# Kernel optimization log

Hardware: AMD Instinct MI355X
Metric: run time of the kernel (lower is better)

Reference implementation:

```python
import math
import jax, jax.numpy as jnp
from jax import lax
import numpy as np

D_MODEL = 2048
BATCH = 4
SEQ = 8192
DEPTH = 4

GRID_W = 64
CTX_LEN = 256
NORM_EPS = 1e-6
N_MOD = 6
HEAD_DIM = 128
N_Q_HEADS = D_MODEL // 256
N_KV_HEADS = 2
GQA_GROUP = N_Q_HEADS // N_KV_HEADS
ATTN_WIDTH = N_Q_HEADS * HEAD_DIM
KV_WIDTH = N_KV_HEADS * HEAD_DIM
ATTN_SCALE = HEAD_DIM ** -0.5
Q_BLOCK = 128
ROPE_AXIS_DIM = HEAD_DIM // 2
ROPE_BASE = 10000.0
CONV_WIDTH = D_MODEL // 2
CONV_K = 3
SSM_GROUP = 16
SSM_WIDTH = 3 * D_MODEL // 8
SSM_GROUPS = SSM_WIDTH // SSM_GROUP
SSM_STATE = 64
SSM_RE_MAX = -1e-4
N_BRANCH = 3
D_FF = 4 * D_MODEL
PROJ_WIDTHS = (CONV_WIDTH, CONV_WIDTH, CONV_WIDTH, SSM_WIDTH, ATTN_WIDTH, KV_WIDTH, KV_WIDTH, N_BRANCH * D_MODEL)
IN_WIDTH = sum(PROJ_WIDTHS)


def rms_norm(x, g):
    xf = x.astype(jnp.float32)
    y = xf * lax.rsqrt(jnp.mean(xf * xf, axis=-1, keepdims=True) + NORM_EPS)
    return (y * g.astype(jnp.float32)).astype(x.dtype)


def modulate(h, shift, scale):
    return h * (1 + scale) + shift


def split_proj(p):
    offs = np.cumsum(PROJ_WIDTHS)[:-1].tolist()
    return jnp.split(p, offs, axis=-1)


def axial_rope_tables(n, dtype):
    rows = n // GRID_W
    row = jnp.repeat(jnp.arange(rows), GRID_W)
    col = jnp.tile(jnp.arange(GRID_W), rows)
    half = ROPE_AXIS_DIM // 2
    inv_freq = ROPE_BASE ** (-jnp.arange(half, dtype=jnp.float32) / half)
    ang_r = row.astype(jnp.float32)[:, None] * inv_freq
    ang_c = col.astype(jnp.float32)[:, None] * inv_freq
    return (jnp.cos(ang_r).astype(dtype), jnp.sin(ang_r).astype(dtype),
            jnp.cos(ang_c).astype(dtype), jnp.sin(ang_c).astype(dtype))


def rotate_half_rope(x, cos, sin):
    x1, x2 = jnp.split(x, 2, axis=-1)
    cos = cos[None, :, None, :]
    sin = sin[None, :, None, :]
    return jnp.concatenate([x1 * cos - x2 * sin, x2 * cos + x1 * sin], axis=-1)


def apply_axial_rope(x, tables):
    cos_r, sin_r, cos_c, sin_c = tables
    x_row, x_col = jnp.split(x, 2, axis=-1)
    return jnp.concatenate([rotate_half_rope(x_row, cos_r, sin_r), rotate_half_rope(x_col, cos_c, sin_c)], axis=-1)


def gqa_attend(q, k, v):
    b, lq = q.shape[:2]
    qg = q.reshape(b, lq, N_KV_HEADS, GQA_GROUP, HEAD_DIM)
    s = jnp.einsum('bqhgd,bkhd->bhgqk', qg, k).astype(jnp.float32) * ATTN_SCALE
    p = jax.nn.softmax(s, axis=-1).astype(v.dtype)
    o = jnp.einsum('bhgqk,bkhd->bqhgd', p, v)
    return o.reshape(b, lq, ATTN_WIDTH)


def blocked_attention(q, k, v):
    b, n = q.shape[:2]
    nblk = n // Q_BLOCK
    qb = jnp.moveaxis(q.reshape(b, nblk, Q_BLOCK, N_Q_HEADS, HEAD_DIM), 1, 0)
    o = lax.map(lambda qq: gqa_attend(qq, k, v), qb)
    return jnp.moveaxis(o, 0, 1).reshape(b, n, ATTN_WIDTH)


def dwconv3_centred(u, w):
    n = u.shape[1]
    up = jnp.pad(u, ((0, 0), (1, 1), (0, 0)))
    return up[:, :n] * w[0] + up[:, 1:n + 1] * w[1] + up[:, 2:] * w[2]


def short_conv_branch(gate_b, gate_c, v, conv_w, w_conv_out):
    return (gate_b * dwconv3_centred(gate_c * v, conv_w)) @ w_conv_out


def ssm_discretise(lam_re, lam_im, log_dt, b_re, b_im):
    lam_re = jnp.minimum(lam_re.astype(jnp.float32), SSM_RE_MAX)
    lam_im = lam_im.astype(jnp.float32)
    dt = jnp.exp(log_dt.astype(jnp.float32))[:, None]
    mag = jnp.exp(lam_re * dt)
    ab_re = mag * jnp.cos(lam_im * dt)
    ab_im = mag * jnp.sin(lam_im * dt)
    nr = ab_re - 1
    den = lam_re * lam_re + lam_im * lam_im
    f_re = (nr * lam_re + ab_im * lam_im) / den
    f_im = (ab_im * lam_re - nr * lam_im) / den
    b_re = b_re.astype(jnp.float32)
    b_im = b_im.astype(jnp.float32)
    bb_re = f_re[..., None] * b_re - f_im[..., None] * b_im
    bb_im = f_re[..., None] * b_im + f_im[..., None] * b_re
    return ab_re, ab_im, bb_re, bb_im


def complex_linear_combine(e1, e2):
    a1r, a1i, b1r, b1i = e1
    a2r, a2i, b2r, b2i = e2
    return (a2r * a1r - a2i * a1i, a2r * a1i + a2i * a1r,
            a2r * b1r - a2i * b1i + b2r, a2r * b1i + a2i * b1r + b2i)


def ssm_states(u, disc, h0):
    ab_re, ab_im, bb_re, bb_im = disc
    bu_re = jnp.einsum('blgp,gnp->blgn', u, bb_re)
    bu_im = jnp.einsum('blgp,gnp->blgn', u, bb_im)
    if h0 is not None:
        h_re, h_im = h0
        bu_re = bu_re.at[:, 0].add(ab_re * h_re - ab_im * h_im)
        bu_im = bu_im.at[:, 0].add(ab_re * h_im + ab_im * h_re)
    l = u.shape[1]
    a_re = jnp.broadcast_to(ab_re, (1, l) + ab_re.shape)
    a_im = jnp.broadcast_to(ab_im, (1, l) + ab_im.shape)
    _, _, h_re, h_im = lax.associative_scan(complex_linear_combine, (a_re, a_im, bu_re, bu_im), axis=1)
    return h_re, h_im


def ssm_readout(h_re, h_im, c_re, c_im):
    return jnp.einsum('blgn,gpn->blgp', h_re, c_re) - jnp.einsum('blgn,gpn->blgp', h_im, c_im)


def glu_out(y, w_glu):
    a, g = jnp.split(jax.nn.gelu(y) @ w_glu, 2, axis=-1)
    return a * jax.nn.sigmoid(g)


def ssm_branch(u_x, u_c, lam_re, lam_im, log_dt, b_re, b_im, c_re, c_im, d_skip, w_glu, need_ctx):
    dtype = u_x.dtype
    bx, n, _ = u_x.shape
    bc, m, _ = u_c.shape
    ux = u_x.astype(jnp.float32).reshape(bx, n, SSM_GROUPS, SSM_GROUP)
    uc = u_c.astype(jnp.float32).reshape(bc, m, SSM_GROUPS, SSM_GROUP)
    dsk = d_skip.astype(jnp.float32).reshape(SSM_GROUPS, SSM_GROUP)
    y_x = dsk * ux
    y_c = dsk * uc if need_ctx else None
    for d in range(2):
        disc = ssm_discretise(lam_re[d], lam_im[d], log_dt[d], b_re[d], b_im[d])
        cr = c_re[d].astype(jnp.float32)
        ci = c_im[d].astype(jnp.float32)
        sx = ux if d == 0 else jnp.flip(ux, axis=1)
        sc = uc if d == 0 else jnp.flip(uc, axis=1)
        hc_re, hc_im = ssm_states(sc, disc, None)
        hx_re, hx_im = ssm_states(sx, disc, (hc_re[:, -1], hc_im[:, -1]))
        yx = ssm_readout(hx_re, hx_im, cr, ci)
        y_x = y_x + (yx if d == 0 else jnp.flip(yx, axis=1))
        if need_ctx:
            yc = ssm_readout(hc_re, hc_im, cr, ci)
            y_c = y_c + (yc if d == 0 else jnp.flip(yc, axis=1))
    out_x = glu_out(y_x.reshape(bx, n, SSM_WIDTH).astype(dtype), w_glu)
    out_c = glu_out(y_c.reshape(bc, m, SSM_WIDTH).astype(dtype), w_glu) if need_ctx else None
    return out_x, out_c


def gated_merge(y_conv, y_ssm, y_attn, gate_logits, w_out):
    g = jax.nn.sigmoid(gate_logits.astype(jnp.float32)).astype(y_conv.dtype)
    g_conv, g_ssm, g_attn = jnp.split(g, N_BRANCH, axis=-1)
    return (g_conv * y_conv + g_ssm * y_ssm + g_attn * y_attn) @ w_out


def hybrid_mixer(hx, hc, w_in, conv_w, w_conv_out, lam_re, lam_im, log_dt, b_re, b_im, c_re, c_im,
                 d_skip, w_glu, q_gain, k_gain, w_attn_out, w_out, rope, need_ctx):
    bx, n, _ = hx.shape
    bc, m, _ = hc.shape
    xa_b, xa_c, xa_v, xs_u, xq, xk, xv, xg = split_proj(hx @ w_in)
    ca_b, ca_c, ca_v, cs_u, cq, ck, cv, cg = split_proj(hc @ w_in)
    ya_x = short_conv_branch(xa_b, xa_c, xa_v, conv_w, w_conv_out)
    ys_x, ys_c = ssm_branch(xs_u, cs_u, lam_re, lam_im, log_dt, b_re, b_im, c_re, c_im, d_skip, w_glu, need_ctx)
    q_x = apply_axial_rope(rms_norm(xq.reshape(bx, n, N_Q_HEADS, HEAD_DIM), q_gain), rope)
    k_x = apply_axial_rope(rms_norm(xk.reshape(bx, n, N_KV_HEADS, HEAD_DIM), k_gain), rope)
    v_x = xv.reshape(bx, n, N_KV_HEADS, HEAD_DIM)
    k_c = rms_norm(ck.reshape(bc, m, N_KV_HEADS, HEAD_DIM), k_gain)
    v_c = cv.reshape(bc, m, N_KV_HEADS, HEAD_DIM)
    k_all = jnp.concatenate([k_c, k_x], axis=1)
    v_all = jnp.concatenate([v_c, v_x], axis=1)
    yc_x = blocked_attention(q_x, k_all, v_all) @ w_attn_out
    out_x = gated_merge(ya_x, ys_x, yc_x, xg, w_out)
    if not need_ctx:
        return out_x, None
    ya_c = short_conv_branch(ca_b, ca_c, ca_v, conv_w, w_conv_out)
    q_c = rms_norm(cq.reshape(bc, m, N_Q_HEADS, HEAD_DIM), q_gain)
    yc_c = gqa_attend(q_c, k_c, v_c) @ w_attn_out
    out_c = gated_merge(ya_c, ys_c, yc_c, cg, w_out)
    return out_x, out_c


def sq_relu_mlp(h, w_up, w_down):
    return jnp.square(jax.nn.relu(h @ w_up)) @ w_down


def setup_inputs(seed: int = 0) -> dict:
    key = jax.random.key(seed)
    ks = jax.random.split(key, 32)
    f32 = jnp.float32

    def nrm(k, shape, s):
        return jax.random.normal(k, shape, f32) * s

    g_shape = (DEPTH, SSM_GROUPS, SSM_STATE)
    n_idx = jnp.arange(SSM_STATE, dtype=f32)
    return {
        "x": nrm(ks[0], (BATCH, SEQ, D_MODEL), 1.0),
        "c": nrm(ks[1], (BATCH, D_MODEL), 1.0),
        "ctx": nrm(ks[2], (BATCH, CTX_LEN, D_MODEL), 1.0),
        "c_ctx": nrm(ks[3], (D_MODEL,), 1.0),
        "w_mod": nrm(ks[4], (DEPTH, D_MODEL, N_MOD * D_MODEL), 0.5 * D_MODEL ** -0.5),
        "b_mod": nrm(ks[5], (DEPTH, N_MOD * D_MODEL), 0.02),
        "g_pre_mix": 1.0 + nrm(ks[6], (DEPTH, D_MODEL), 0.05),
        "g_post_mix": 1.0 + nrm(ks[7], (DEPTH, D_MODEL), 0.05),
        "g_pre_mlp": 1.0 + nrm(ks[8], (DEPTH, D_MODEL), 0.05),
        "g_post_mlp": 1.0 + nrm(ks[9], (DEPTH, D_MODEL), 0.05),
        "w_in": nrm(ks[10], (DEPTH, D_MODEL, IN_WIDTH), D_MODEL ** -0.5),
        "conv_w": nrm(ks[11], (DEPTH, CONV_K, CONV_WIDTH), CONV_K ** -0.5),
        "w_conv_out": nrm(ks[12], (DEPTH, CONV_WIDTH, D_MODEL), CONV_WIDTH ** -0.5),
        "ssm_lam_re": -0.5 + nrm(ks[13], (DEPTH, 2, SSM_GROUPS, SSM_STATE), 0.01),
# ... rest of the reference not shown
```

## Files before the change

kernel.hip:

```cpp
#include <hip/hip_runtime.h>
#include <cstdio>
#include <cstdint>
#include <cmath>

#ifndef MK_PER_PHASE
#define MK_PER_PHASE 0
#endif

#define LAS __attribute__((address_space(3)))
#define GAS __attribute__((address_space(1)))
typedef unsigned short bf16_t;
typedef short bf16x8 __attribute__((ext_vector_type(8)));
typedef short s16x4 __attribute__((ext_vector_type(4)));
typedef float f32x2 __attribute__((ext_vector_type(2)));
typedef float f32x4 __attribute__((ext_vector_type(4)));
typedef float f32x16 __attribute__((ext_vector_type(16)));
typedef unsigned u32x2 __attribute__((ext_vector_type(2)));
typedef unsigned u32x4 __attribute__((ext_vector_type(4)));
typedef GAS unsigned gu32;

constexpr int D = 2048, NBATCH = 4, SEQ = 8192, CTXL = 256, DEPTH = 4;
constexpr int ML = NBATCH * SEQ, MC = NBATCH * CTXL, M = ML + MC;
constexpr int NIN = 11520, FF = 8192, NMOD = 6 * D;
constexpr int C_AB = 0, C_AC = 1024, C_AV = 2048, C_SU = 3072, C_Q = 3840, C_K = 4864, C_V = 5120, C_GC = 5376, C_GS = 7424, C_GA = 9472;
constexpr int C_O = C_AC, C_Y = C_SU;
constexpr int SG = 48, SGR = 1280, SGV = 1056;
constexpr float NORM_EPS = 1e-6f;

constexpr size_t MiB = 1u << 20;
constexpr size_t WS_CTL = 0, CTL_ZERO_BYTES = 1 * MiB;
constexpr size_t WS_MOD = 1 * MiB;
constexpr size_t WS_ROPE = 2 * MiB;
constexpr size_t WS_ETAB = 3 * MiB;
constexpr size_t WS_BB = 10 * MiB;
constexpr size_t WS_MT = 13 * MiB;
constexpr size_t WS_CTXR = 25 * MiB;
constexpr size_t WS_WIN = 33 * MiB, WS_WCO = 78 * MiB, WS_WGLU = 82 * MiB, WS_WAO = 88 * MiB, WS_WOUT = 92 * MiB, WS_WUP = 100 * MiB, WS_WDN = 132 * MiB;
constexpr size_t WS_W1 = 164 * MiB, WS_W3 = 176 * MiB;
constexpr size_t WS_XN = 212 * MiB, WS_MX = 344 * MiB, WS_ASSM = 476 * MiB, WS_S = 566 * MiB, WS_P = 626 * MiB;
constexpr size_t WS_END = WS_P + (size_t)M * NIN * 2 + MiB;
constexpr size_t WS_UP = WS_P;
static_assert((size_t)M * FF * 2 <= (size_t)M * NIN * 2, "UP overlay");
constexpr int CW_BAR = 4096;

constexpr int LDS_BYTES = 147456, MISC_OFF = LDS_BYTES - 256;

#define RLX_AGENT __ATOMIC_RELAXED, __HIP_MEMORY_SCOPE_AGENT
#define LDS_WAIT() asm volatile("s_waitcnt lgkmcnt(0)" ::: "memory")
__device__ __forceinline__ unsigned cvt_pk_bf16(float lo, float hi) { unsigned r; asm volatile("v_cvt_pk_bf16_f32 %0, %1, %2" : "=v"(r) : "v"(lo), "v"(hi)); return r; }
__device__ __forceinline__ float bf_lo(unsigned w) { return __uint_as_float(w << 16); }
__device__ __forceinline__ float bf_hi(unsigned w) { return __uint_as_float(w & 0xffff0000u); }
__device__ __forceinline__ float wave_sum(float v) {
#pragma unroll
    for (int o = 1; o < 64; o <<= 1) v += __shfl_xor(v, o);
    return v;
// ... 55 lines not shown
            asm volatile("s_waitcnt vmcnt(0)" ::: "memory");
        } else {
            XB_SPIN(xb_ld(&bar[XB_XGEN(b.x)]) == gen, bar);
            __builtin_amdgcn_fence(__ATOMIC_ACQUIRE, "agent");
            asm volatile("s_waitcnt vmcnt(0)" ::: "memory");
        }
    }
    __syncthreads();
}

namespace pg8 {
constexpr int BM = 256, BK = 64, HALF = 128, HTB = HALF * BK * 2, STAGE_BYTES = 8 * HTB, NXCD = 8, WGM = 8;
__host__ __device__ __forceinline__ int lds_byte(int r, int c) { const int st = (r >> 4) * 2 + (c >> 5), rr = r & 15, cc = c & 31, ob = rr * 64 + cc * 2; return st * 1024 + (ob ^ (((ob >> 9) & 1) << 5)); }
__host__ __device__ __forceinline__ void stage_rc(int b, int& R, int& C) { const int st = b / 1024, sb = b % 1024, swz = sb ^ (((sb >> 9) & 1) << 5); R = (st >> 1) * 16 + swz / 64; C = (st & 1) * 32 + (swz % 64) / 2; }
__host__ __device__ __forceinline__ int perm32(int rho) { const int n = rho >> 4, i = rho & 15; return 8 * (i >> 2) + 4 * n + (i & 3); }
struct Unit { int pm, pn; };
struct Gemm { const bf16_t* A; const bf16_t* Bt; int lda, ldb, K; };
struct StaticOrder {
    int nM, nN, nwg, G, c;
    __device__ void init(int M_, int N_, int G_, int c_) { nM = M_ / BM; nN = N_ / BM; nwg = nM * nN; G = G_; c = c_; }
    __device__ bool next(int i, Unit& u) const {
        const long L = (long)i * G + c; if (L >= nwg) return false;
        int wgid = (int)L; { const int q = nwg / NXCD, r = nwg % NXCD, xcd = wgid % NXCD, off = wgid / NXCD; wgid = (xcd < r ? xcd * (q + 1) : r * (q + 1) + (xcd - r) * q) + off; }
        const int nig = WGM * nN, gid = wgid / nig, fm = gid * WGM, gsz = (nM - fm) < WGM ? (nM - fm) : WGM;
        u.pm = fm + ((wgid % nig) % gsz); u.pn = (wgid % nig) / gsz; return true;
    }
};
struct GroupOrder {
    int nj, nunits, G, c;
    __device__ void init(int nj_, int G_, int c_) { nj = nj_; nunits = SG * 5 * nj_; G = G_; c = c_; }
    __device__ bool next(int i, Unit& u) const {
        const int L = i * G + c; if (L >= nunits) return false;
        u.pm = L / nj; u.pn = (u.pm / 5) * nj + (L % nj); return true;
    }
};

template <class Epi, class Sched>
__device__ __forceinline__ void gemm_phase(LAS unsigned char* lds, const Gemm g, const Sched& S, const Epi& E) {
    int tid_ = threadIdx.x; asm volatile("" : "+v"(tid_));
    const int tid = tid_, wid = __builtin_amdgcn_readfirstlane(tid >> 6), lane = tid & 63, wr = wid >> 2, wc = wid & 3, fr = lane & 15, fq = lane >> 4;
    const int nt = g.K / BK;
    unsigned voffA[2], voffB[2];
#pragma unroll
    for (int i = 0; i < 2; ++i) { int R, C; stage_rc(tid * 16 + i * 8192, R, C); const int Rb = Epi::PERM ? ((R & ~31) + perm32(R & 31)) : R;
        voffA[i] = (unsigned)(R * g.lda + C) * 2u; voffB[i] = (unsigned)(Rb * g.ldb + C) * 2u; }
    const size_t kstep = (size_t)(BK * 2);
    const size_t hA = (size_t)HALF * g.lda * 2, hB = (size_t)HALF * g.ldb * 2, tA = 2 * hA, tB = 2 * hB;
    const unsigned ldsw = (unsigned)wid * 1024u;
    const int aoff = lds_byte(wr * 64 + fr, fq * 8), boff = lds_byte(wc * 32 + fr, fq * 8);
#define PG8_SA(b, h) (((b) * 2 + (h)) * HTB)
#define PG8_SB(b, h) ((4 + (b) * 2 + (h)) * HTB)
#define PG8_STAGE(bufoff, gbase, voff) do { _Pragma("unroll") for (int _i = 0; _i < 2; ++_i) \
        __builtin_amdgcn_global_load_lds((const unsigned*)((const char*)(gbase) + (voff)[_i]), (LAS unsigned*)(lds + (bufoff) + ldsw + _i * 8192), 16, 0, 0); } while (0)
#define PG8_LDA(dst, b, h) do { _Pragma("unroll") for (int m = 0; m < 4; ++m) _Pragma("unroll") for (int k = 0; k < 2; ++k) dst[m][k] = *(const LAS bf16x8*)(lds + PG8_SA(b, h) + aoff + m * 2048 + k * 1024); } while (0)
#define PG8_LDB(dst, b, h) do { _Pragma("unroll") for (int n = 0; n < 2; ++n) _Pragma("unroll") for (int k = 0; k < 2; ++k) dst[n][k] = *(const LAS bf16x8*)(lds + PG8_SB(b, h) + boff + n * 2048 + k * 1024); } while (0)
#define PG8_MMA(ai, bj, At, Bt) do { __builtin_amdgcn_s_setprio(1); _Pragma("unroll") for (int m = 0; m < 4; ++m) _Pragma("unroll") for (int n = 0; n < 2; ++n) _Pragma("unroll") for (int k = 0; k < 2; ++k) \
// ... 2 lines not shown
#define PG8_WAIT_L(n) asm volatile("s_waitcnt lgkmcnt(" #n ")" ::: "memory")
#define PG8_BAR __builtin_amdgcn_s_barrier()
#define PG8_SCHED __builtin_amdgcn_sched_barrier(0)
    Unit cur, nxt; int ui = 0;
    if (!S.next(0, cur)) return;
    f32x4 acc[2][2][4][2];
#pragma unroll
    for (int a = 0; a < 2; ++a)
#pragma unroll
        for (int b = 0; b < 2; ++b)
#pragma unroll
            for (int m = 0; m < 4; ++m)
#pragma unroll
                for (int n = 0; n < 2; ++n) acc[a][b][m][n] = (f32x4){0.f, 0.f, 0.f, 0.f};
    bf16x8 At[4][2], B0[2][2], B1[2][2];
    const char* cA = (const char*)g.A + (size_t)cur.pm * tA; const char* cB = (const char*)g.Bt + (size_t)cur.pn * tB;
    PG8_STAGE(PG8_SB(0, 0), cB, voffB); PG8_STAGE(PG8_SB(0, 1), cB + hB, voffB); PG8_STAGE(PG8_SA(0, 0), cA, voffA); PG8_STAGE(PG8_SA(0, 1), cA + hA, voffA);
    if (wr == 1) PG8_BAR;
    PG8_WAIT_V(2); PG8_BAR;
    PG8_STAGE(PG8_SB(1, 0), cB + kstep, voffB); PG8_STAGE(PG8_SA(1, 0), cA + kstep, voffA); PG8_STAGE(PG8_SB(1, 1), cB + hB + kstep, voffB);
    PG8_WAIT_V(6); PG8_BAR;
    for (;;) {
        const bool has_next = S.next(ui + 1, nxt);
        const char* nA = has_next ? (const char*)g.A + (size_t)nxt.pm * tA : cA; const char* nB = has_next ? (const char*)g.Bt + (size_t)nxt.pn * tB : cB;
        for (int t = 0; t < nt; t += 2) {
            const bool last = (t == nt - 2);
            const char* a1 = cA + (size_t)(t + 1) * kstep;
            const char* a2 = last ? nA : cA + (size_t)(t + 2) * kstep; const char* b2 = last ? nB : cB + (size_t)(t + 2) * kstep;
            const char* a3 = a2 + kstep; const char* b3 = b2 + kstep;
            PG8_LDB(B0, 0, 0); PG8_LDB(B1, 0, 1); PG8_SCHED; PG8_LDA(At, 0, 0); PG8_STAGE(PG8_SA(1, 1), a1 + hA, voffA);
            PG8_WAIT_V(8); PG8_WAIT_L(0); PG8_BAR; PG8_MMA(0, 0, At, B0); PG8_MMA(0, 1, At, B1); PG8_BAR; PG8_SCHED;
            PG8_LDA(At, 0, 1); PG8_STAGE(PG8_SB(0, 0), b2, voffB); PG8_STAGE(PG8_SB(0, 1), b2 + hB, voffB); PG8_STAGE(PG8_SA(0, 0), a2, voffA);
            PG8_WAIT_V(8); PG8_WAIT_L(0); PG8_BAR; PG8_MMA(1, 0, At, B0); PG8_MMA(1, 1, At, B1); PG8_BAR; PG8_SCHED;
            PG8_LDB(B0, 1, 0); PG8_LDB(B1, 1, 1); PG8_SCHED; PG8_LDA(At, 1, 0); PG8_STAGE(PG8_SA(0, 1), a2 + hA, voffA);
            PG8_WAIT_V(8); PG8_WAIT_L(0); PG8_BAR; PG8_MMA(0, 0, At, B0); PG8_MMA(0, 1, At, B1); PG8_BAR; PG8_SCHED;
            PG8_LDA(At, 1, 1); PG8_STAGE(PG8_SB(1, 0), b3, voffB); PG8_STAGE(PG8_SB(1, 1), b3 + hB, voffB); PG8_STAGE(PG8_SA(1, 0), a3, voffA);
            PG8_WAIT_V(8); PG8_WAIT_L(0); PG8_BAR; PG8_MMA(1, 0, At, B0); PG8_MMA(1, 1, At, B1); PG8_BAR; PG8_SCHED;
        }
        if (wr == 0) PG8_BAR;
// ... 31 lines not shown
template <int ACT> struct EpiBf16 {
    static constexpr bool PERM = true;
    bf16_t* O; int ldc;
    __device__ __forceinline__ void operator()(AccRef acc, const Unit& u, int wr, int wc, int fr, int fq) const {
        const int row0 = u.pm * BM + wr * 64 + fr, col0 = u.pn * BM + wc * 32 + 8 * fq;
#pragma unroll
        for (int ai = 0; ai < 2; ++ai)
#pragma unroll
            for (int m = 0; m < 4; ++m) { bf16_t* rowp = O + (size_t)(row0 + ai * HALF + m * 16) * ldc + col0;
#pragma unroll
                for (int bj = 0; bj < 2; ++bj) { f32x4 v0 = acc[ai][bj][m][0], v1 = acc[ai][bj][m][1];
                    if (ACT == 1) {
#pragma unroll
                        for (int e = 0; e < 4; ++e) { const float a = fmaxf(v0[e], 0.f), b = fmaxf(v1[e], 0.f); v0[e] = a * a; v1[e] = b * b; } }
                    *(u32x4*)(rowp + bj * HALF) = pack8(v0, v1); } }
    }
};
struct EpiProj {
    static constexpr bool PERM = true;
    bf16_t* P; bf16_t* Assm;
    __device__ __forceinline__ void operator()(AccRef acc, const Unit& u, int wr, int wc, int fr, int fq) const {
        const int row0 = u.pm * BM + wr * 64 + fr, col0 = u.pn * BM + wc * 32 + 8 * fq;
        if (u.pn >= 12 && u.pn < 15) {
#pragma unroll
            for (int ai = 0; ai < 2; ++ai)
#pragma unroll
                for (int m = 0; m < 4; ++m) { const int r = row0 + ai * HALF + m * 16;
#pragma unroll
                    for (int bj = 0; bj < 2; ++bj) { const int c = col0 + bj * HALF - C_SU, gq = c >> 4, p0 = c & 15;
                        bf16_t* dst = Assm + ((size_t)(gq * SGR + (r >> 5)) * 768 + (r & 31) * 16 + p0);
// ... 370 lines not shown
            const int ncol = part * 64 + (ch >> 6), kc = ch & 63, dir = ncol >> 7, prt = (ncol >> 6) & 1, n = ncol & 63, s = kc >> 1, q0 = (kc & 1) * 8, e = dir == 0 ? 31 - s : s;
            const float er = Es[((dir * 64 + n) * 33 + e) * 2], ei = Es[((dir * 64 + n) * 33 + e) * 2 + 1];
            float v[8];
#pragma unroll
            for (int i = 0; i < 8; ++i) { const float br = Bs[((dir * 64 + n) * 16 + q0 + i) * 2], bi = Bs[((dir * 64 + n) * 16 + q0 + i) * 2 + 1];
                v[i] = prt == 0 ? (er * br - ei * bi) : (er * bi + ei * br); }
            u32x4 w; w.x = cvt_pk_bf16(v[0], v[1]); w.y = cvt_pk_bf16(v[2], v[3]); w.z = cvt_pk_bf16(v[4], v[5]); w.w = cvt_pk_bf16(v[6], v[7]);
            *(u32x4*)(W1 + ((size_t)(gq * 256 + ncol) * 512 + kc * 8)) = w;
        }
        __syncthreads();
    }
}

template <int MODE>
__device__ __forceinline__ void row_pass(LAS unsigned char* lds, int bid, int G, int tid, int wave, int lane,
                                         const float* xin, float* xout, const float* cin, float* cout, const bf16_t* Y, bf16_t* XN,
                                         const float* gpost, const float* gpre, const float* modg  , int gate_off,
                                         const float* modn  , int shift_off, int scale_off) {
    LAS float* V = (LAS float*)lds;
    int cur = -1;
    const int nblk = (MODE == 2 ? ML : M) / 16;
    for (int blk = bid; blk < nblk; blk += G) {
        const int row0 = blk * 16, jb = row0 < ML ? row0 / SEQ : 4;
        if (jb != cur) {
            __syncthreads();
            for (int i = tid; i < D; i += 512) {
                if (cur < 0) { if (MODE != 0) V[i] = gpost[i]; if (MODE != 2) V[D + i] = gpre[i]; }
                if (MODE != 0) V[2 * D + i] = modg[(size_t)jb * NMOD + gate_off + i];
                if (MODE != 2) { V[3 * D + i] = modn[(size_t)jb * NMOD + shift_off + i]; V[4 * D + i] = 1.0f + modn[(size_t)jb * NMOD + scale_off + i]; }
            }
            cur = jb;
            __syncthreads();
        }
#pragma unroll 1
        for (int rr = 0; rr < 2; ++rr) {
            const int row = row0 + wave * 2 + rr;
            const float* xs = row < ML ? xin + (size_t)row * D : cin + (size_t)(row - ML) * D;
            float* xd = row < ML ? xout + (size_t)row * D : cout + (size_t)(row - ML) * D;
            f32x4 x[8];
#pragma unroll
            for (int j = 0; j < 8; ++j) x[j] = *(const f32x4*)(xs + 4 * lane + 256 * j);
            if (MODE != 0) {
                f32x4 y[8]; float ss = 0.f;
#pragma unroll
                for (int j = 0; j < 8; ++j) { const u32x2 w = *(const u32x2*)(Y + (size_t)row * D + 4 * lane + 256 * j);
                    y[j] = (f32x4){bf_lo(w.x), bf_hi(w.x), bf_lo(w.y), bf_hi(w.y)}; ss += (y[j].x * y[j].x + y[j].y * y[j].y) + (y[j].z * y[j].z + y[j].w * y[j].w); }
                const float rstd = rsqrtf(wave_sum(ss) * (1.f / D) + NORM_EPS);
#pragma unroll
                for (int j = 0; j < 8; ++j) { const f32x4 gp = *(const LAS f32x4*)(V + 4 * lane + 256 * j), gt = *(const LAS f32x4*)(V + 2 * D + 4 * lane + 256 * j);
                    x[j] = x[j] + gt * (y[j] * rstd * gp);
                    *(f32x4*)(xd + 4 * lane + 256 * j) = x[j]; }
            }
            if (MODE != 2) {
                float ss = 0.f;
#pragma unroll
                for (int j = 0; j < 8; ++j) ss += (x[j].x * x[j].x + x[j].y * x[j].y) + (x[j].z * x[j].z + x[j].w * x[j].w);
                const float rstd = rsqrtf(wave_sum(ss) * (1.f / D) + NORM_EPS);
#pragma unroll
                for (int j = 0; j < 8; ++j) { const f32x4 gp = *(const LAS f32x4*)(V + D + 4 * lane + 256 * j), sh = *(const LAS f32x4*)(V + 3 * D + 4 * lane + 256 * j), sc = *(const LAS f32x4*)(V + 4 * D + 4 * lane + 256 * j);
                    const f32x4 h = sh + sc * (x[j] * rstd * gp);
                    u32x2 w; w.x = cvt_pk_bf16(h.x, h.y); w.y = cvt_pk_bf16(h.z, h.w);
                    *(u32x2*)(XN + (size_t)row * D + 4 * lane + 256 * j) = w; }
            }
        }
    }
    __syncthreads();
}

__device__ __forceinline__ void conv_pass(const Args& a, int l, int bid, int G, int wave, int lane) {
    bf16_t* P = (bf16_t*)(a.ws + WS_P);
    const int c = (wave & 1) * 512 + 8 * lane;
    const float* cw = a.in[I_CONVW] + (size_t)l * 3 * 1024 + c;
    float w0[8], w1[8], w2[8];
#pragma unroll
    for (int i = 0; i < 8; ++i) { w0[i] = cw[i]; w1[i] = cw[1024 + i]; w2[i] = cw[2048 + i]; }
    for (int blk = bid; blk < M / 16; blk += G) {
        const int r0 = blk * 16 + (wave >> 1) * 4;
        const int s0 = r0 < ML ? (r0 / SEQ) * SEQ : ML + ((r0 - ML) / CTXL) * CTXL, s1 = s0 + (r0 < ML ? SEQ : CTXL);
        float u[6][8];
#pragma unroll
        for (int k = 0; k < 6; ++k) { const int r = r0 - 1 + k;
            if (r >= s0 && r < s1) { f32x4 c0, c1, v0, v1; pg8::unpack8(*(const u32x4*)(P + (size_t)r * NIN + C_AC + c), c0, c1); pg8::unpack8(*(const u32x4*)(P + (size_t)r * NIN + C_AV + c), v0, v1);
#pragma unroll
                for (int i = 0; i < 4; ++i) { u[k][i] = c0[i] * v0[i]; u[k][4 + i] = c1[i] * v1[i]; } }
            else {
#pragma unroll
                for (int i = 0; i < 8; ++i) u[k][i] = 0.f; } }
#pragma unroll
        for (int k = 0; k < 4; ++k) { bf16_t* pb = P + (size_t)(r0 + k) * NIN + C_AB + c; f32x4 b0, b1; pg8::unpack8(*(const u32x4*)pb, b0, b1);
#pragma unroll
            for (int i = 0; i < 4; ++i) { b0[i] *= w0[i] * u[k][i] + w1[i] * u[k + 1][i] + w2[i] * u[k + 2][i]; b1[i] *= w0[4 + i] * u[k][4 + i] + w1[4 + i] * u[k + 1][4 + i] + w2[4 + i] * u[k + 2][4 + i]; }
            *(u32x4*)pb = pg8::pack8(b0, b1); }
// ... 80 lines not shown
    bf16_t* const P = (bf16_t*)(ws + WS_P); bf16_t* const XN = (bf16_t*)(ws + WS_XN); bf16_t* const MX = (bf16_t*)(ws + WS_MX); bf16_t* const UP = (bf16_t*)(ws + WS_UP); \
    bf16_t* const ASSM = (bf16_t*)(ws + WS_ASSM); float* const SST = (float*)(ws + WS_S); float* const CTXR = (float*)(ws + WS_CTXR); float* const MOD = (float*)(ws + WS_MOD); \
    (void)P; (void)XN; (void)MX; (void)UP; (void)ASSM; (void)SST; (void)CTXR; (void)MOD;

    if (PH(0)) { PHASE_ARGS
        float* ROPE = (float*)(ws + WS_ROPE);
        for (int idx = gtid; idx < 4096; idx += NTHR) { const int pos = idx >> 5, i = idx & 31; const double inv = exp(-(double)i * (9.210340371976184 / 32.0)); double s, c; sincos((double)pos * inv, &s, &c); ROPE[idx] = (float)c; ROPE[4096 + idx] = (float)s; }
        ssm_tables_t1(a, gtid, NTHR);
        mod_gemv(a, lds, bid, G, tid, wave, lane);
        __syncthreads();
        convert_weights(a, 0, lds, gw, NGW, wave, lane);
        SEAM(0);
    }
    if (PH(1)) { PHASE_ARGS
        ssm_tables_t2(a, lds, bid, G, tid);
        row_pass<0>(lds, bid, G, tid, wave, lane, a.in[I_X], a.out, a.in[I_CTX], CTXR, MX, XN, a.in[I_GPREMIX], a.in[I_GPREMIX], MOD, 0, MOD, 0, D);
        SEAM(1);
    }
    for (int l = 0; l < DEPTH; ++l) {
        const int pb = 2 + 12 * l;
        if (PH(pb + 0)) { PHASE_ARGS
            ssm_fill(a, l, lds, bid, G, tid);
            pg8::Gemm g{XN, (const bf16_t*)(ws + WS_WIN), D, D, D}; pg8::StaticOrder S; S.init(M, NIN, G, bid);
            pg8::EpiProj E{P, ASSM};
            pg8::gemm_phase(lds, g, S, E);
            SEAM(pb + 0);
        }
        if (PH(pb + 1)) { PHASE_ARGS
            { pg8::Gemm g{ASSM, (const bf16_t*)(ws + WS_W1), 768, 512, 512}; pg8::GroupOrder S; S.init(1, G, bid); pg8::EpiState E{SST}; pg8::gemm_phase(lds, g, S, E); }
            conv_pass(a, l, bid, G, wave, lane);
            qk_pass(a, l, gw, NGW, lane);
            SEAM(pb + 1);
        }
        if (PH(pb + 2)) { PHASE_ARGS ssm_scan(a, l, bid, G, wave, lane); SEAM(pb + 2); }
        if (PH(pb + 3)) { PHASE_ARGS
            { pg8::Gemm g{ASSM, (const bf16_t*)(ws + WS_W3), 768, 768, 768}; pg8::GroupOrder S; S.init(2, G, bid); pg8::EpiSsmY E{P}; pg8::gemm_phase(lds, g, S, E); }
            for (int u = bid; u < 1056; u += G) {
                const bool lat = u < 1024; int b, hq, qb;
                if (lat) { const int xcd = u & 7, idx = (u >> 3) & 31, rnd = u >> 8; b = xcd >> 1; hq = (xcd & 1) * 4 + (idx >> 3); qb = (idx & 7) + 8 * rnd; }
                else { const int c = u - 1024; b = c >> 3; hq = c & 7; qb = 0; }
                const int kvh = hq >> 2;
                const size_t r0 = lat ? (size_t)b * SEQ + (size_t)qb * 256 : (size_t)(ML + b * CTXL);
                const bf16_t* Kc = P + (size_t)(ML + b * CTXL) * NIN + C_K + kvh * 128;
                const bf16_t* Kl = P + (size_t)b * SEQ * NIN + C_K + kvh * 128;
                attn::attn_unit(P + r0 * NIN + C_Q + hq * 128, Kc, Kl, P + r0 * NIN + C_O + hq * 128, CTXL, lat ? CTXL + SEQ : CTXL, (char*)lds_raw);
            }
            SEAM(pb + 3);
        }
        if (PH(pb + 4)) { PHASE_ARGS pg8::Gemm g{P + C_AB, (const bf16_t*)(ws + WS_WCO), NIN, 1024, 1024}; pg8::StaticOrder S; S.init(M, D, G, bid); pg8::EpiMerge<false> E{XN, P, C_GC}; pg8::gemm_phase(lds, g, S, E); SEAM(pb + 4); }
        if (PH(pb + 5)) { PHASE_ARGS pg8::Gemm g{P + C_Y, (const bf16_t*)(ws + WS_WGLU), NIN, 768, 768}; pg8::StaticOrder S; S.init(M, 4096, G, bid); pg8::EpiGlu E{XN, P}; pg8::gemm_phase(lds, g, S, E); SEAM(pb + 5); }
        if (PH(pb + 6)) { PHASE_ARGS pg8::Gemm g{P + C_O, (const bf16_t*)(ws + WS_WAO), NIN, 1024, 1024}; pg8::StaticOrder S; S.init(M, D, G, bid); pg8::EpiMerge<true> E{XN, P, C_GA}; pg8::gemm_phase(lds, g, S, E); SEAM(pb + 6); }
        if (PH(pb + 7)) { PHASE_ARGS pg8::Gemm g{XN, (const bf16_t*)(ws + WS_WOUT), D, D, D}; pg8::StaticOrder S; S.init(M, D, G, bid); pg8::EpiBf16<0> E{MX, D}; pg8::gemm_phase(lds, g, S, E); SEAM(pb + 7); }
        if (PH(pb + 8)) { PHASE_ARGS
            const float* modl = MOD + (size_t)l * 5 * NMOD;
            row_pass<1>(lds, bid, G, tid, wave, lane, l == 0 ? a.in[I_X] : a.out, a.out, l == 0 ? a.in[I_CTX] : CTXR, CTXR, MX, XN, a.in[I_GPOSTMIX] + l * D, a.in[I_GPREMLP] + l * D, modl, 2 * D, modl, 3 * D, 4 * D);
            SEAM(pb + 8);
        }
        if (PH(pb + 9)) { PHASE_ARGS pg8::Gemm g{XN, (const bf16_t*)(ws + WS_WUP), D, D, D}; pg8::StaticOrder S; S.init(M, FF, G, bid); pg8::EpiBf16<1> E{UP, FF}; pg8::gemm_phase(lds, g, S, E); SEAM(pb + 9); }
        if (PH(pb + 10)) { PHASE_ARGS pg8::Gemm g{UP, (const bf16_t*)(ws + WS_WDN), FF, FF, FF}; pg8::StaticOrder S; S.init(M, D, G, bid); pg8::EpiBf16<0> E{MX, D}; pg8::gemm_phase(lds, g, S, E); SEAM(pb + 10); }
        if (PH(pb + 11)) { PHASE_ARGS
            const float* modl = MOD + (size_t)l * 5 * NMOD;
            if (l + 1 < DEPTH) {
                row_pass<1>(lds, bid, G, tid, wave, lane, a.out, a.out, CTXR, CTXR, MX, XN, a.in[I_GPOSTMLP] + l * D, a.in[I_GPREMIX] + (l + 1) * D, modl, 5 * D, modl + 5 * NMOD, 0, D);
                convert_weights(a, l + 1, lds, gw, NGW, wave, lane);
                SEAM(pb + 11);
            } else {
                row_pass<2>(lds, bid, G, tid, wave, lane, a.out, a.out, CTXR, CTXR, MX, XN, a.in[I_GPOSTMLP] + l * D, a.in[I_GPOSTMLP] + l * D, modl, 5 * D, modl, 0, 0);
            }
        }
    }
#undef PH
#undef PHASE_ARGS
#undef SEAM
}

constexpr int N_PHASES = 2 + 12 * DEPTH;
extern "C" void kernel_launch(void* const* d_in, const int* in_sizes, int n_in, void* d_out, int out_size, void* d_ws, size_t ws_size, hipStream_t stream) {
    static int grid = 0;
    if (grid == 0) {
        if (n_in != 28 || in_sizes[0] != ML * D || out_size != ML * D || ws_size < WS_END) { fprintf(stderr, "kernel_launch: shape/workspace mismatch (n_in %d, ws %zu < %zu?)\n", n_in, ws_size, (size_t)WS_END); grid = -1; return; }
        int dev = 0, cus = 0, per_cu = 0;
        if (hipGetDevice(&dev) != hipSuccess || hipDeviceGetAttribute(&cus, hipDeviceAttributeMultiprocessorCount, dev) != hipSuccess) { grid = -1; return; }
// ... 19 lines not shown
```

Baseline: 24.08 ms.

## Split-K context rows, skip final-layer context work, overlap conv/qk with SSM scan

```diff
diff --git a/kernel.hip b/kernel.hip
--- a/kernel.hip
+++ b/kernel.hip
@@ -5,6 +5,12 @@
 
 #ifndef MK_PER_PHASE
 #define MK_PER_PHASE 0
+#endif
+#ifndef REP_BIG
+#define REP_BIG 1
+#endif
+#ifndef REP_ATT
+#define REP_ATT 1
 #endif
 
 #define LAS __attribute__((address_space(3)))
@@ -38,7 +44,8 @@
 constexpr size_t WS_WIN = 33 * MiB, WS_WCO = 78 * MiB, WS_WGLU = 82 * MiB, WS_WAO = 88 * MiB, WS_WOUT = 92 * MiB, WS_WUP = 100 * MiB, WS_WDN = 132 * MiB;
 constexpr size_t WS_W1 = 164 * MiB, WS_W3 = 176 * MiB;
 constexpr size_t WS_XN = 212 * MiB, WS_MX = 344 * MiB, WS_ASSM = 476 * MiB, WS_S = 566 * MiB, WS_P = 626 * MiB;
-constexpr size_t WS_END = WS_P + (size_t)M * NIN * 2 + MiB;
+constexpr size_t WS_PART = WS_P + (size_t)M * NIN * 2 + MiB;
+constexpr size_t WS_END = WS_PART + (size_t)8 * MC * D * 4;
 constexpr size_t WS_UP = WS_P;
 static_assert((size_t)M * FF * 2 <= (size_t)M * NIN * 2, "UP overlay");
 constexpr int CW_BAR = 4096;
@@ -124,24 +131,38 @@
 __host__ __device__ __forceinline__ int lds_byte(int r, int c) { const int st = (r >> 4) * 2 + (c >> 5), rr = r & 15, cc = c & 31, ob = rr * 64 + cc * 2; return st * 1024 + (ob ^ (((ob >> 9) & 1) << 5)); }
 __host__ __device__ __forceinline__ void stage_rc(int b, int& R, int& C) { const int st = b / 1024, sb = b % 1024, swz = sb ^ (((sb >> 9) & 1) << 5); R = (st >> 1) * 16 + swz / 64; C = (st & 1) * 32 + (swz % 64) / 2; }
 __host__ __device__ __forceinline__ int perm32(int rho) { const int n = rho >> 4, i = rho & 15; return 8 * (i >> 2) + 4 * n + (i & 3); }
-struct Unit { int pm, pn; };
+struct Unit { int pm, pn, koff, nt, kind; };
 struct Gemm { const bf16_t* A; const bf16_t* Bt; int lda, ldb, K; };
 struct StaticOrder {
-    int nM, nN, nwg, G, c;
-    __device__ void init(int M_, int N_, int G_, int c_) { nM = M_ / BM; nN = N_ / BM; nwg = nM * nN; G = G_; c = c_; }
-    __device__ bool next(int i, Unit& u) const {
+    int nM, nN, nwg, G, c, ntk;
+    __device__ __forceinline__ void init(int M_, int N_, int K_, int G_, int c_) { nM = M_ / BM; nN = N_ / BM; nwg = nM * nN; G = G_; c = c_; ntk = K_ / BK; }
+    __device__ __forceinline__ bool next(int i, Unit& u) const {
         const long L = (long)i * G + c; if (L >= nwg) return false;
+        u.koff = 0; u.nt = ntk; u.kind = 0;
         int wgid = (int)L; { const int q = nwg / NXCD, r = nwg % NXCD, xcd = wgid % NXCD, off = wgid / NXCD; wgid = (xcd < r ? xcd * (q + 1) : r * (q + 1) + (xcd - r) * q) + off; }
         const int nig = WGM * nN, gid = wgid / nig, fm = gid * WGM, gsz = (nM - fm) < WGM ? (nM - fm) : WGM;
         u.pm = fm + ((wgid % nig) % gsz); u.pn = (wgid % nig) / gsz; return true;
     }
 };
 struct GroupOrder {
-    int nj, nunits, G, c;
-    __device__ void init(int nj_, int G_, int c_) { nj = nj_; nunits = SG * 5 * nj_; G = G_; c = c_; }
-    __device__ bool next(int i, Unit& u) const {
+    int nj, nunits, G, c, ntk;
+    __device__ __forceinline__ void init(int nj_, int K_, int G_, int c_) { nj = nj_; nunits = SG * 5 * nj_; G = G_; c = c_; ntk = K_ / BK; }
+    __device__ __forceinline__ bool next(int i, Unit& u) const {
         const int L = i * G + c; if (L >= nunits) return false;
-        u.pm = L / nj; u.pn = (u.pm / 5) * nj + (L % nj); return true;
+        u.pm = L / nj; u.pn = (u.pm / 5) * nj + (L % nj); u.koff = 0; u.nt = ntk; u.kind = 0; return true;
+    }
+};
+struct SplitCtxOrder {
+    StaticOrder so; int nlat, nN, ntk8, kq, G, c; bool ctx;
+    __device__ __forceinline__ void init(int N_, int K_, int G_, int c_, bool ctx_) { so.init(ML, N_, K_, G_, c_); nN = N_ / BM; G = G_; c = c_; ctx = ctx_; kq = K_ / 8; ntk8 = K_ / (8 * BK);
+        nlat = c_ < so.nwg ? (so.nwg - c_ + G_ - 1) / G_ : 0; }
+    __device__ __forceinline__ bool next(int i, Unit& u) const {
+        Unit a; a.pm = 0; a.pn = 0; a.koff = 0; a.nt = 0; a.kind = 0;
+        const bool la = so.next(i, a);
+        const int L = (i - nlat) * G + c; const bool lc = ctx && !la && L >= 0 && L < 32 * nN;
+        const int ks = L & 7;
+        u.pm = la ? a.pm : ML / BM + (L >> 3) / nN; u.pn = la ? a.pn : (L >> 3) % nN; u.koff = la ? 0 : ks * kq; u.nt = la ? a.nt : ntk8; u.kind = la ? 0 : 1 + ks;
+        return la || lc;
     }
 };
 
@@ -149,7 +170,6 @@
 __device__ __forceinline__ void gemm_phase(LAS unsigned char* lds, const Gemm g, const Sched& S, const Epi& E) {
     int tid_ = threadIdx.x; asm volatile("" : "+v"(tid_));
     const int tid = tid_, wid = __builtin_amdgcn_readfirstlane(tid >> 6), lane = tid & 63, wr = wid >> 2, wc = wid & 3, fr = lane & 15, fq = lane >> 4;
-    const int nt = g.K / BK;
     unsigned voffA[2], voffB[2];
 #pragma unroll
     for (int i = 0; i < 2; ++i) { int R, C; stage_rc(tid * 16 + i * 8192, R, C); const int Rb = Epi::PERM ? ((R & ~31) + perm32(R & 31)) : R;
@@ -182,7 +202,7 @@
 #pragma unroll
                 for (int n = 0; n < 2; ++n) acc[a][b][m][n] = (f32x4){0.f, 0.f, 0.f, 0.f};
     bf16x8 At[4][2], B0[2][2], B1[2][2];
-    const char* cA = (const char*)g.A + (size_t)cur.pm * tA; const char* cB = (const char*)g.Bt + (size_t)cur.pn * tB;
+    const char* cA = (const char*)g.A + (size_t)cur.pm * tA + (size_t)cur.koff * 2; const char* cB = (const char*)g.Bt + (size_t)cur.pn * tB + (size_t)cur.koff * 2;
     PG8_STAGE(PG8_SB(0, 0), cB, voffB); PG8_STAGE(PG8_SB(0, 1), cB + hB, voffB); PG8_STAGE(PG8_SA(0, 0), cA, voffA); PG8_STAGE(PG8_SA(0, 1), cA + hA, voffA);
     if (wr == 1) PG8_BAR;
     PG8_WAIT_V(2); PG8_BAR;
@@ -190,7 +210,8 @@
     PG8_WAIT_V(6); PG8_BAR;
     for (;;) {
         const bool has_next = S.next(ui + 1, nxt);
-        const char* nA = has_next ? (const char*)g.A + (size_t)nxt.pm * tA : cA; const char* nB = has_next ? (const char*)g.Bt + (size_t)nxt.pn * tB : cB;
+        const char* nA = has_next ? (const char*)g.A + (size_t)nxt.pm * tA + (size_t)nxt.koff * 2 : cA; const char* nB = has_next ? (const char*)g.Bt + (size_t)nxt.pn * tB + (size_t)nxt.koff * 2 : cB;
+        const int nt = cur.nt;
         for (int t = 0; t < nt; t += 2) {
             const bool last = (t == nt - 2);
             const char* a1 = cA + (size_t)(t + 1) * kstep;
@@ -252,6 +273,29 @@
 #pragma unroll
                         for (int e = 0; e < 4; ++e) { const float a = fmaxf(v0[e], 0.f), b = fmaxf(v1[e], 0.f); v0[e] = a * a; v1[e] = b * b; } }
                     *(u32x4*)(rowp + bj * HALF) = pack8(v0, v1); } }
+    }
+};
+struct EpiBf16Part {
+    static constexpr bool PERM = true;
+    bf16_t* O; float* PART;
+    __device__ __forceinline__ void operator()(AccRef acc, const Unit& u, int wr, int wc, int fr, int fq) const {
+        const int row0 = u.pm * BM + wr * 64 + fr, col0 = u.pn * BM + wc * 32 + 8 * fq;
+        if (u.kind == 0) {
+#pragma unroll
+            for (int ai = 0; ai < 2; ++ai)
+#pragma unroll
+                for (int m = 0; m < 4; ++m) { bf16_t* rowp = O + (size_t)(row0 + ai * HALF + m * 16) * D + col0;
+#pragma unroll
+                    for (int bj = 0; bj < 2; ++bj) *(u32x4*)(rowp + bj * HALF) = pack8(acc[ai][bj][m][0], acc[ai][bj][m][1]); }
+        } else {
+            float* pb = PART + (size_t)(u.kind - 1) * MC * D;
+#pragma unroll
+            for (int ai = 0; ai < 2; ++ai)
+#pragma unroll
+                for (int m = 0; m < 4; ++m) { float* rowp = pb + (size_t)(row0 - ML + ai * HALF + m * 16) * D + col0;
+#pragma unroll
+                    for (int bj = 0; bj < 2; ++bj) { *(f32x4*)(rowp + bj * HALF) = acc[ai][bj][m][0]; *(f32x4*)(rowp + bj * HALF + 4) = acc[ai][bj][m][1]; } }
+        }
     }
 };
 struct EpiProj {
@@ -652,12 +696,12 @@
 
 template <int MODE>
 __device__ __forceinline__ void row_pass(LAS unsigned char* lds, int bid, int G, int tid, int wave, int lane,
-                                         const float* xin, float* xout, const float* cin, float* cout, const bf16_t* Y, bf16_t* XN,
+                                         const float* xin, float* xout, const float* cin, float* cout, const bf16_t* Y, const float* YP  , int nrows, bf16_t* XN,
                                          const float* gpost, const float* gpre, const float* modg  , int gate_off,
                                          const float* modn  , int shift_off, int scale_off) {
     LAS float* V = (LAS float*)lds;
     int cur = -1;
-    const int nblk = (MODE == 2 ? ML : M) / 16;
+    const int nblk = nrows / 16;
     for (int blk = bid; blk < nblk; blk += G) {
         const int row0 = blk * 16, jb = row0 < ML ? row0 / SEQ : 4;
         if (jb != cur) {
@@ -681,8 +725,13 @@
             if (MODE != 0) {
                 f32x4 y[8]; float ss = 0.f;
 #pragma unroll
-                for (int j = 0; j < 8; ++j) { const u32x2 w = *(const u32x2*)(Y + (size_t)row * D + 4 * lane + 256 * j);
-                    y[j] = (f32x4){bf_lo(w.x), bf_hi(w.x), bf_lo(w.y), bf_hi(w.y)}; ss += (y[j].x * y[j].x + y[j].y * y[j].y) + (y[j].z * y[j].z + y[j].w * y[j].w); }
+                for (int j = 0; j < 8; ++j) {
+                    if (row < ML) { const u32x2 w = *(const u32x2*)(Y + (size_t)row * D + 4 * lane + 256 * j); y[j] = (f32x4){bf_lo(w.x), bf_hi(w.x), bf_lo(w.y), bf_hi(w.y)}; }
+                    else { const float* yp = YP + (size_t)(row - ML) * D + 4 * lane + 256 * j; f32x4 s = *(const f32x4*)yp;
+#pragma unroll
+                        for (int ks = 1; ks < 8; ++ks) s += *(const f32x4*)(yp + (size_t)ks * MC * D);
+                        y[j] = s; }
+                    ss += (y[j].x * y[j].x + y[j].y * y[j].y) + (y[j].z * y[j].z + y[j].w * y[j].w); }
                 const float rstd = rsqrtf(wave_sum(ss) * (1.f / D) + NORM_EPS);
 #pragma unroll
                 for (int j = 0; j < 8; ++j) { const f32x4 gp = *(const LAS f32x4*)(V + 4 * lane + 256 * j), gt = *(const LAS f32x4*)(V + 2 * D + 4 * lane + 256 * j);
@@ -705,15 +754,15 @@
     __syncthreads();
 }
 
-__device__ __forceinline__ void conv_pass(const Args& a, int l, int bid, int G, int wave, int lane) {
+__device__ __forceinline__ void conv_pass(const Args& a, int l, int wk, int nwk, int lane) {
     bf16_t* P = (bf16_t*)(a.ws + WS_P);
-    const int c = (wave & 1) * 512 + 8 * lane;
+    const int c = (wk & 1) * 512 + 8 * lane;
     const float* cw = a.in[I_CONVW] + (size_t)l * 3 * 1024 + c;
     float w0[8], w1[8], w2[8];
 #pragma unroll
     for (int i = 0; i < 8; ++i) { w0[i] = cw[i]; w1[i] = cw[1024 + i]; w2[i] = cw[2048 + i]; }
-    for (int blk = bid; blk < M / 16; blk += G) {
-        const int r0 = blk * 16 + (wave >> 1) * 4;
+    for (int it = wk; it < (M / 16) * 8; it += nwk) {
+        const int r0 = (it >> 3) * 16 + ((it >> 1) & 3) * 4;
         const int s0 = r0 < ML ? (r0 / SEQ) * SEQ : ML + ((r0 - ML) / CTXL) * CTXL, s1 = s0 + (r0 < ML ? SEQ : CTXL);
         float u[6][8];
 #pragma unroll
@@ -824,28 +873,32 @@
     }
     if (PH(1)) { PHASE_ARGS
         ssm_tables_t2(a, lds, bid, G, tid);
-        row_pass<0>(lds, bid, G, tid, wave, lane, a.in[I_X], a.out, a.in[I_CTX], CTXR, MX, XN, a.in[I_GPREMIX], a.in[I_GPREMIX], MOD, 0, MOD, 0, D);
+        row_pass<0>(lds, bid, G, tid, wave, lane, a.in[I_X], a.out, a.in[I_CTX], CTXR, MX, (const float*)(ws + WS_PART), M, XN, a.in[I_GPREMIX], a.in[I_GPREMIX], MOD, 0, MOD, 0, D);
         SEAM(1);
     }
     for (int l = 0; l < DEPTH; ++l) {
         const int pb = 2 + 12 * l;
+        const int Meff = l + 1 < DEPTH ? M : ML;
         if (PH(pb + 0)) { PHASE_ARGS
             ssm_fill(a, l, lds, bid, G, tid);
-            pg8::Gemm g{XN, (const bf16_t*)(ws + WS_WIN), D, D, D}; pg8::StaticOrder S; S.init(M, NIN, G, bid);
+            pg8::Gemm g{XN, (const bf16_t*)(ws + WS_WIN), D, D, D}; pg8::StaticOrder S; S.init(M, NIN, D, G, bid);
             pg8::EpiProj E{P, ASSM};
-            pg8::gemm_phase(lds, g, S, E);
+            for (int rep = 0; rep < REP_BIG; ++rep) pg8::gemm_phase(lds, g, S, E);
             SEAM(pb + 0);
         }
         if (PH(pb + 1)) { PHASE_ARGS
-            { pg8::Gemm g{ASSM, (const bf16_t*)(ws + WS_W1), 768, 512, 512}; pg8::GroupOrder S; S.init(1, G, bid); pg8::EpiState E{SST}; pg8::gemm_phase(lds, g, S, E); }
-            conv_pass(a, l, bid, G, wave, lane);
-            qk_pass(a, l, gw, NGW, lane);
+            { pg8::Gemm g{ASSM, (const bf16_t*)(ws + WS_W1), 768, 512, 512}; pg8::GroupOrder S; S.init(1, 512, G, bid); pg8::EpiState E{SST}; pg8::gemm_phase(lds, g, S, E); }
             SEAM(pb + 1);
         }
-        if (PH(pb + 2)) { PHASE_ARGS ssm_scan(a, l, bid, G, wave, lane); SEAM(pb + 2); }
+        if (PH(pb + 2)) { PHASE_ARGS
+            if (wave < 2) ssm_scan(a, l, bid, G, wave, lane);
+            else { const int wk = bid * 6 + (wave - 2), nwk = G * 6; conv_pass(a, l, wk, nwk, lane); qk_pass(a, l, wk, nwk, lane); }
+            SEAM(pb + 2);
+        }
         if (PH(pb + 3)) { PHASE_ARGS
-            { pg8::Gemm g{ASSM, (const bf16_t*)(ws + WS_W3), 768, 768, 768}; pg8::GroupOrder S; S.init(2, G, bid); pg8::EpiSsmY E{P}; pg8::gemm_phase(lds, g, S, E); }
-            for (int u = bid; u < 1056; u += G) {
+            { pg8::Gemm g{ASSM, (const bf16_t*)(ws + WS_W3), 768, 768, 768}; pg8::GroupOrder S; S.init(2, 768, G, bid); pg8::EpiSsmY E{P}; pg8::gemm_phase(lds, g, S, E); }
+            for (int rep = 0; rep < REP_ATT; ++rep)
+            for (int u = bid; u < (l + 1 < DEPTH ? 1056 : 1024); u += G) {
                 const bool lat = u < 1024; int b, hq, qb;
                 if (lat) { const int xcd = u & 7, idx = (u >> 3) & 31, rnd = u >> 8; b = xcd >> 1; hq = (xcd & 1) * 4 + (idx >> 3); qb = (idx & 7) + 8 * rnd; }
                 else { const int c = u - 1024; b = c >> 3; hq = c & 7; qb = 0; }
@@ -857,25 +910,25 @@
             }
             SEAM(pb + 3);
         }
-        if (PH(pb + 4)) { PHASE_ARGS pg8::Gemm g{P + C_AB, (const bf16_t*)(ws + WS_WCO), NIN, 1024, 1024}; pg8::StaticOrder S; S.init(M, D, G, bid); pg8::EpiMerge<false> E{XN, P, C_GC}; pg8::gemm_phase(lds, g, S, E); SEAM(pb + 4); }
-        if (PH(pb + 5)) { PHASE_ARGS pg8::Gemm g{P + C_Y, (const bf16_t*)(ws + WS_WGLU), NIN, 768, 768}; pg8::StaticOrder S; S.init(M, 4096, G, bid); pg8::EpiGlu E{XN, P}; pg8::gemm_phase(lds, g, S, E); SEAM(pb + 5); }
-        if (PH(pb + 6)) { PHASE_ARGS pg8::Gemm g{P + C_O, (const bf16_t*)(ws + WS_WAO), NIN, 1024, 1024}; pg8::StaticOrder S; S.init(M, D, G, bid); pg8::EpiMerge<true> E{XN, P, C_GA}; pg8::gemm_phase(lds, g, S, E); SEAM(pb + 6); }
-        if (PH(pb + 7)) { PHASE_ARGS pg8::Gemm g{XN, (const bf16_t*)(ws + WS_WOUT), D, D, D}; pg8::StaticOrder S; S.init(M, D, G, bid); pg8::EpiBf16<0> E{MX, D}; pg8::gemm_phase(lds, g, S, E); SEAM(pb + 7); }
+        if (PH(pb + 4)) { PHASE_ARGS pg8::Gemm g{P + C_AB, (const bf16_t*)(ws + WS_WCO), NIN, 1024, 1024}; pg8::StaticOrder S; S.init(Meff, D, 1024, G, bid); pg8::EpiMerge<false> E{XN, P, C_GC}; pg8::gemm_phase(lds, g, S, E); SEAM(pb + 4); }
+        if (PH(pb + 5)) { PHASE_ARGS pg8::Gemm g{P + C_Y, (const bf16_t*)(ws + WS_WGLU), NIN, 768, 768}; pg8::StaticOrder S; S.init(Meff, 4096, 768, G, bid); pg8::EpiGlu E{XN, P}; pg8::gemm_phase(lds, g, S, E); SEAM(pb + 5); }
+        if (PH(pb + 6)) { PHASE_ARGS pg8::Gemm g{P + C_O, (const bf16_t*)(ws + WS_WAO), NIN, 1024, 1024}; pg8::StaticOrder S; S.init(Meff, D, 1024, G, bid); pg8::EpiMerge<true> E{XN, P, C_GA}; pg8::gemm_phase(lds, g, S, E); SEAM(pb + 6); }
+        if (PH(pb + 7)) { PHASE_ARGS pg8::Gemm g{XN, (const bf16_t*)(ws + WS_WOUT), D, D, D}; pg8::SplitCtxOrder S; S.init(D, D, G, bid, l + 1 < DEPTH); pg8::EpiBf16Part E{MX, (float*)(ws + WS_PART)}; pg8::gemm_phase(lds, g, S, E); SEAM(pb + 7); }
         if (PH(pb + 8)) { PHASE_ARGS
             const float* modl = MOD + (size_t)l * 5 * NMOD;
-            row_pass<1>(lds, bid, G, tid, wave, lane, l == 0 ? a.in[I_X] : a.out, a.out, l == 0 ? a.in[I_CTX] : CTXR, CTXR, MX, XN, a.in[I_GPOSTMIX] + l * D, a.in[I_GPREMLP] + l * D, modl, 2 * D, modl, 3 * D, 4 * D);
+            row_pass<1>(lds, bid, G, tid, wave, lane, l == 0 ? a.in[I_X] : a.out, a.out, l == 0 ? a.in[I_CTX] : CTXR, CTXR, MX, (const float*)(ws + WS_PART), Meff, XN, a.in[I_GPOSTMIX] + l * D, a.in[I_GPREMLP] + l * D, modl, 2 * D, modl, 3 * D, 4 * D);
             SEAM(pb + 8);
         }
-        if (PH(pb + 9)) { PHASE_ARGS pg8::Gemm g{XN, (const bf16_t*)(ws + WS_WUP), D, D, D}; pg8::StaticOrder S; S.init(M, FF, G, bid); pg8::EpiBf16<1> E{UP, FF}; pg8::gemm_phase(lds, g, S, E); SEAM(pb + 9); }
-        if (PH(pb + 10)) { PHASE_ARGS pg8::Gemm g{UP, (const bf16_t*)(ws + WS_WDN), FF, FF, FF}; pg8::StaticOrder S; S.init(M, D, G, bid); pg8::EpiBf16<0> E{MX, D}; pg8::gemm_phase(lds, g, S, E); SEAM(pb + 10); }
+        if (PH(pb + 9)) { PHASE_ARGS pg8::Gemm g{XN, (const bf16_t*)(ws + WS_WUP), D, D, D}; pg8::StaticOrder S; S.init(Meff, FF, D, G, bid); pg8::EpiBf16<1> E{UP, FF}; for (int rep = 0; rep < REP_BIG; ++rep) pg8::gemm_phase(lds, g, S, E); SEAM(pb + 9); }
+        if (PH(pb + 10)) { PHASE_ARGS pg8::Gemm g{UP, (const bf16_t*)(ws + WS_WDN), FF, FF, FF}; pg8::SplitCtxOrder S; S.init(D, FF, G, bid, l + 1 < DEPTH); pg8::EpiBf16Part E{MX, (float*)(ws + WS_PART)}; for (int rep = 0; rep < REP_BIG; ++rep) pg8::gemm_phase(lds, g, S, E); SEAM(pb + 10); }
         if (PH(pb + 11)) { PHASE_ARGS
             const float* modl = MOD + (size_t)l * 5 * NMOD;
             if (l + 1 < DEPTH) {
-                row_pass<1>(lds, bid, G, tid, wave, lane, a.out, a.out, CTXR, CTXR, MX, XN, a.in[I_GPOSTMLP] + l * D, a.in[I_GPREMIX] + (l + 1) * D, modl, 5 * D, modl + 5 * NMOD, 0, D);
+                row_pass<1>(lds, bid, G, tid, wave, lane, a.out, a.out, CTXR, CTXR, MX, (const float*)(ws + WS_PART), M, XN, a.in[I_GPOSTMLP] + l * D, a.in[I_GPREMIX] + (l + 1) * D, modl, 5 * D, modl + 5 * NMOD, 0, D);
                 convert_weights(a, l + 1, lds, gw, NGW, wave, lane);
                 SEAM(pb + 11);
             } else {
-                row_pass<2>(lds, bid, G, tid, wave, lane, a.out, a.out, CTXR, CTXR, MX, XN, a.in[I_GPOSTMLP] + l * D, a.in[I_GPOSTMLP] + l * D, modl, 5 * D, modl, 0, 0);
+                row_pass<2>(lds, bid, G, tid, wave, lane, a.out, a.out, CTXR, CTXR, MX, (const float*)(ws + WS_PART), ML, XN, a.in[I_GPOSTMLP] + l * D, a.in[I_GPOSTMLP] + l * D, modl, 5 * D, modl, 0, 0);
             }
         }
     }
```

New measurement: 23.86 ms. No clear change (-0.9%).
